# Performance work log

Measured on AMD Instinct MI355X. Metric: run time of the kernel, lower is better.

## Reference

```python
"""Two layers of a bidirectional hybrid encoder trunk (Griffin-style gated parallel token mixers).

Each layer computes:
  h = RMSNorm(x)
  one combined input projection h @ w_in, whose columns are partitioned into
    A: windowed GQA (8 q heads, 2 kv heads, |i-j| <= 128, learned per-head sink logit, QK-norm + RoPE)
    B: bidirectional order-2 Hyena (v, x1, x2 after centred width-3 depthwise convs; implicit two-sided
       long filters from an FFN over sinusoidal position features times an exponential decay window,
       applied by FFT convolution with zero padding to 2L)
    C: differential attention (4 heads, two softmax maps per head, learned lambda, QK-norm + RoPE,
       per-head RMS sub-norm, dense over all keys in 128-query blocks)
    G: three per-channel sigmoid gate logits (one D_MODEL-wide gate per branch)
  each branch projected to D_MODEL, merged as sum_i sigmoid(G_i) * branch_i, then one output projection
  x = x + merged @ w_out
  x = x + SwiGLU(RMSNorm(x))
Inputs: x (BATCH, SEQ, D_MODEL) float32 plus per-layer parameters stacked along a leading DEPTH axis.
Output: (BATCH, SEQ, D_MODEL).
"""
import math
import jax
import jax.numpy as jnp
from jax import lax

D_MODEL = 1024
BATCH = 8
SEQ = 2048
DEPTH = 2

HEAD_DIM = 64
ROPE_THETA = 10000.0
RMS_EPS = 1e-6
NEG_INF = -1e30
BLOCK = 128

A_Q_HEADS = 8
A_KV_HEADS = 2
A_GROUP = A_Q_HEADS // A_KV_HEADS
WINDOW = 128
A_Q_WIDTH = A_Q_HEADS * HEAD_DIM
A_KV_WIDTH = A_KV_HEADS * HEAD_DIM

HY_WIDTH = D_MODEL // 2
HY_ORDER = 2
HY_DIRS = 2
HY_SHORT = 3
HY_BANDS = 16
HY_POS_DIM = 1 + 2 * HY_BANDS
HY_FILTER_HIDDEN = 64
HY_DECAY_TARGET = 1e-2
HY_FAST_PCT = 0.3
HY_SLOW_PCT = 1.5

C_HEADS = 4
C_WIDTH = C_HEADS * 2 * HEAD_DIM

N_BRANCH = 3
IN_SIZES = (A_Q_WIDTH, A_KV_WIDTH, A_KV_WIDTH, (HY_ORDER + 1) * HY_WIDTH, C_WIDTH, C_WIDTH, C_WIDTH, N_BRANCH * D_MODEL)
IN_COLS = sum(IN_SIZES)
IN_SPLITS = tuple(sum(IN_SIZES[:i + 1]) for i in range(len(IN_SIZES) - 1))

D_FF = -(-8 * D_MODEL // (3 * 256)) * 256


def rms_norm(x, g):
    xf = x.astype(jnp.float32)
    y = xf * lax.rsqrt(jnp.mean(xf * xf, axis=-1, keepdims=True) + RMS_EPS)
    return (y * g.astype(jnp.float32)).astype(x.dtype)


def rope_tables(seq):
    pos = jnp.arange(seq, dtype=jnp.float32)
    inv = ROPE_THETA ** (-jnp.arange(0, HEAD_DIM, 2, dtype=jnp.float32) / HEAD_DIM)
    ang = pos[:, None] * inv[None, :]
    return jnp.cos(ang), jnp.sin(ang)


def apply_rope(x, cos, sin):
    c = cos[None, :, None, :].astype(x.dtype)
    s = sin[None, :, None, :].astype(x.dtype)
    x1, x2 = jnp.split(x, 2, axis=-1)
    return jnp.concatenate([x1 * c - x2 * s, x2 * c + x1 * s], axis=-1)


def window_attention(q, k, v, sink):
    B, S = q.shape[0], q.shape[1]
    nb = S // BLOCK
    span = BLOCK + 2 * WINDOW
    qb = q.reshape(B, nb, BLOCK, A_KV_HEADS, A_GROUP, HEAD_DIM)
    pad = ((0, 0), (WINDOW, WINDOW), (0, 0), (0, 0))
    kp = jnp.pad(k, pad)
    vp = jnp.pad(v, pad)
    idx = jnp.arange(nb)[:, None] * BLOCK + jnp.arange(span)[None, :]
    kb = kp[:, idx]
    vb = vp[:, idx]
    s = jnp.einsum('bnqhgd,bnkhd->bnhgqk', qb, kb).astype(jnp.float32) / math.sqrt(HEAD_DIM)
    q_pos = jnp.arange(nb)[:, None] * BLOCK + jnp.arange(BLOCK)[None, :]
    k_pos = idx - WINDOW
    dist = k_pos[:, None, :] - q_pos[:, :, None]
    valid = (jnp.abs(dist) <= WINDOW) & (k_pos[:, None, :] >= 0) & (k_pos[:, None, :] < S)
    s = jnp.where(valid[None, :, None, None], s, NEG_INF)
    sink_b = jnp.broadcast_to(sink.astype(jnp.float32).reshape(A_KV_HEADS, A_GROUP)[None, None, :, :, None, None], s.shape[:-1] + (1,))
    p = jax.nn.softmax(jnp.concatenate([s, sink_b], axis=-1), axis=-1)[..., :-1]
    o = jnp.einsum('bnhgqk,bnkhd->bnqhgd', p.astype(v.dtype), vb)
    return o.reshape(B, S, A_Q_HEADS * HEAD_DIM)


def diff_attention(q, k, v, lam):
    B, S = q.shape[0], q.shape[1]
    nb = S // BLOCK
    qb = q.reshape(B, nb, BLOCK, C_HEADS, 2, HEAD_DIM).transpose(1, 0, 3, 4, 2, 5)
    kt = k.transpose(0, 2, 3, 1, 4)
    vt = v.transpose(0, 2, 1, 3)

    def one_block(qblk):
        s = jnp.einsum('bhcqd,bhckd->bhcqk', qblk, kt).astype(jnp.float32) / math.sqrt(HEAD_DIM)
        p = jax.nn.softmax(s, axis=-1)
        a = p[:, :, 0] - lam * p[:, :, 1]
        return jnp.einsum('bhqk,bhkd->bhqd', a.astype(v.dtype), vt)

    o = lax.map(one_block, qb)
    return o.transpose(1, 0, 3, 2, 4).reshape(B, S, C_HEADS, 2 * HEAD_DIM)


def short_conv(u, w, b):
    L = u.shape[1]
    up = jnp.pad(u, ((0, 0), (1, 1), (0, 0)))
    return up[:, :L] * w[0] + up[:, 1:L + 1] * w[1] + up[:, 2:] * w[2] + b


def hyena_filters(L, w1, b1, f1, w2, b2, f2, w3):
    f32 = jnp.float32
    pos = jnp.arange(L, dtype=f32)
    t = pos / max(L - 1, 1)
    bands = jnp.arange(1, HY_BANDS + 1, dtype=f32)
    ang = 2.0 * math.pi * pos[:, None] * bands[None, :] / L
    z = jnp.concatenate([t[:, None], jnp.cos(ang), jnp.sin(ang)], axis=-1)
    h = jnp.sin(f1.astype(f32) * (z @ w1.astype(f32) + b1.astype(f32)))
    h = jnp.sin(f2.astype(f32) * (h @ w2.astype(f32) + b2.astype(f32)))
    h = (h @ w3.astype(f32)).reshape(L, HY_ORDER, HY_DIRS, HY_WIDTH)
    min_decay = math.log(HY_DECAY_TARGET) / HY_SLOW_PCT
    max_decay = math.log(HY_DECAY_TARGET) / HY_FAST_PCT
    deltas = jnp.abs(jnp.linspace(min_decay, max_decay, HY_WIDTH, dtype=f32))
    decay = jnp.exp(-t[:, None] * deltas[None, :])
    h = h * decay[:, None, None, :]
    fwd, bwd = h[:, :, 0], h[:, :, 1]
    c = jnp.concatenate([fwd[:1] + bwd[:1], fwd[1:], jnp.zeros_like(fwd[:1]), bwd[1:][::-1]], axis=0)
    return c * lax.rsqrt(jnp.sum(c * c, axis=0, keepdims=True) + RMS_EPS)


def fft_conv(u, cf):
    L = u.shape[1]
    U = jnp.fft.rfft(u.astype(jnp.float32), n=2 * L, axis=1)
    y = jnp.fft.irfft(U * cf[None], n=2 * L, axis=1)[:, :L]
    return y.astype(u.dtype)


def hyena_branch(u, conv_w, conv_b, w1, b1, f1, w2, b2, f2, w3, hy_d):
    L = u.shape[1]
    u = short_conv(u, conv_w, conv_b)
    v, x1, x2 = jnp.split(u, 3, axis=-1)
    cf = jnp.fft.rfft(hyena_filters(L, w1, b1, f1, w2, b2, f2, w3), axis=0)
    z = x1 * (fft_conv(v, cf[:, 0]) + hy_d[0] * v)
    z = x2 * (fft_conv(z, cf[:, 1]) + hy_d[1] * z)
    return z


def setup_inputs(seed: int = 0) -> dict:
    key = jax.random.key(seed)
    ks = jax.random.split(key, 40)

    def nrm(i, shape, scale):
        return jax.random.normal(ks[i], shape, dtype=jnp.float32) * scale

    def gain(i, shape):
        return 1.0 + nrm(i, shape, 0.05)

    L = DEPTH
    return {
        'x': nrm(0, (BATCH, SEQ, D_MODEL), 1.0),
        'norm1_g': gain(1, (L, D_MODEL)),
        'w_in': nrm(2, (L, D_MODEL, IN_COLS), D_MODEL ** -0.5),
        'sink_a': nrm(3, (L, A_Q_HEADS), 0.5),
        'qn_a': gain(4, (L, HEAD_DIM)),
        'kn_a': gain(5, (L, HEAD_DIM)),
        'conv_w': nrm(6, (L, HY_SHORT, (HY_ORDER + 1) * HY_WIDTH), 0.6),
        'conv_b': nrm(7, (L, (HY_ORDER + 1) * HY_WIDTH), 0.01),
        'filt_w1': nrm(8, (L, HY_POS_DIM, HY_FILTER_HIDDEN), HY_POS_DIM ** -0.5),
        'filt_b1': nrm(9, (L, HY_FILTER_HIDDEN), 0.1),
        'filt_f1': gain(10, (L, HY_FILTER_HIDDEN)),
        'filt_w2': nrm(11, (L, HY_FILTER_HIDDEN, HY_FILTER_HIDDEN), HY_FILTER_HIDDEN ** -0.5),
        'filt_b2': nrm(12, (L, HY_FILTER_HIDDEN), 0.1),
        'filt_f2': gain(13, (L, HY_FILTER_HIDDEN)),
        'filt_w3': nrm(14, (L, HY_FILTER_HIDDEN, HY_ORDER * HY_DIRS * HY_WIDTH), HY_FILTER_HIDDEN ** -0.5),
        'hy_d': nrm(15, (L, HY_ORDER, HY_WIDTH), 0.1),
        'qn_c': gain(16, (L, HEAD_DIM)),
        'kn_c': gain(17, (L, HEAD_DIM)),
        'lam_q1': nrm(18, (L, HEAD_DIM), 0.1),
        'lam_k1': nrm(19, (L, HEAD_DIM), 0.1),
        'lam_q2': nrm(20, (L, HEAD_DIM), 0.1),
        'lam_k2': nrm(21, (L, HEAD_DIM), 0.1),
        'subln_c': gain(22, (L, 2 * HEAD_DIM)),
        'w_oa': nrm(23, (L, A_Q_WIDTH, D_MODEL), A_Q_WIDTH ** -0.5),
        'w_ob': nrm(24, (L, HY_WIDTH, D_MODEL), HY_WIDTH ** -0.5),
        'w_oc': nrm(25, (L, C_WIDTH, D_MODEL), C_WIDTH ** -0.5),
        'w_out': nrm(26, (L, D_MODEL, D_MODEL), D_MODEL ** -0.5),
        'norm2_g': gain(27, (L, D_MODEL)),
        'ffn_w1': nrm(28, (L, D_MODEL, D_FF), D_MODEL ** -0.5),
        'ffn_w3': nrm(29, (L, D_MODEL, D_FF), D_MODEL ** -0.5),
        'ffn_w2': nrm(30, (L, D_FF, D_MODEL), D_FF ** -0.5),
    }


def reference(x, norm1_g, w_in, sink_a, qn_a, kn_a, conv_w, conv_b, filt_w1, filt_b1, filt_f1, filt_w2, filt_b2, filt_f2, filt_w3, hy_d, qn_c, kn_c, lam_q1, lam_k1, lam_q2, lam_k2, subln_c, w_oa, w_ob, w_oc, w_out, norm2_g, ffn_w1, ffn_w3, ffn_w2):
    B, S = x.shape[0], x.shape[1]
    cos, sin = rope_tables(S)
    for l in range(DEPTH):
        h = rms_norm(x, norm1_g[l])
        proj = h @ w_in[l]
        qa, ka, va, hy_in, qc, kc, vc, gate_logits = jnp.split(proj, IN_SPLITS, axis=-1)

        qa = apply_rope(rms_norm(qa.reshape(B, S, A_Q_HEADS, HEAD_DIM), qn_a[l]), cos, sin)
        ka = apply_rope(rms_norm(ka.reshape(B, S, A_KV_HEADS, HEAD_DIM), kn_a[l]), cos, sin)
        va = va.reshape(B, S, A_KV_HEADS, HEAD_DIM)
        out_a = window_attention(qa, ka, va, sink_a[l])

        out_b = hyena_branch(hy_in, conv_w[l], conv_b[l], filt_w1[l], filt_b1[l], filt_f1[l], filt_w2[l], filt_b2[l], filt_f2[l], filt_w3[l], hy_d[l])

        lambda_init = 0.8 - 0.6 * math.exp(-0.3 * l)
        lam = (jnp.exp(jnp.sum(lam_q1[l].astype(jnp.float32) * lam_k1[l].astype(jnp.float32)))
               - jnp.exp(jnp.sum(lam_q2[l].astype(jnp.float32) * lam_k2[l].astype(jnp.float32)))
               + lambda_init)
        qc = apply_rope(rms_norm(qc.reshape(B, S, 2 * C_HEADS, HEAD_DIM), qn_c[l]), cos, sin).reshape(B, S, C_HEADS, 2, HEAD_DIM)
        kc = apply_rope(rms_norm(kc.reshape(B, S, 2 * C_HEADS, HEAD_DIM), kn_c[l]), cos, sin).reshape(B, S, C_HEADS, 2, HEAD_DIM)
        vc = vc.reshape(B, S, C_HEADS, 2 * HEAD_DIM)
        out_c = diff_attention(qc, kc, vc, lam)
        out_c = (rms_norm(out_c, subln_c[l]) * (1.0 - lambda_init)).reshape(B, S, C_WIDTH)

        g = jax.nn.sigmoid(gate_logits.astype(jnp.float32)).reshape(B, S, N_BRANCH, D_MODEL).astype(x.dtype)
        merged = (g[:, :, 0] * (out_a @ w_oa[l])
                  + g[:, :, 1] * (out_b @ w_ob[l])
                  + g[:, :, 2] * (out_c @ w_oc[l]))
        x = x + merged @ w_out[l]

        h2 = rms_norm(x, norm2_g[l])
        x = x + (jax.nn.silu(h2 @ ffn_w1[l]) * (h2 @ ffn_w3[l])) @ ffn_w2[l]
    return x
```

## Files before the change

kernel.hip:

```cpp
#include <hip/hip_runtime.h>
#include <hip/hip_cooperative_groups.h>
#include <cstdint>
#include <cstdio>
namespace cg = cooperative_groups;

#define LAS __attribute__((address_space(3)))
typedef unsigned short bf16_t;
typedef short bf16x8 __attribute__((ext_vector_type(8)));
typedef short s16x4 __attribute__((ext_vector_type(4)));
typedef float f32x2 __attribute__((ext_vector_type(2)));
typedef float f32x4 __attribute__((ext_vector_type(4)));
typedef float f32x16 __attribute__((ext_vector_type(16)));
typedef unsigned u32x2 __attribute__((ext_vector_type(2)));
typedef unsigned u32x4 __attribute__((ext_vector_type(4)));
typedef __bf16 bf16x2_t __attribute__((ext_vector_type(2)));

constexpr int DM = 1024, NBATCH = 8, SEQ = 2048, MTOK = NBATCH * SEQ, DEPTH = 2;
constexpr int INC = 6912, NMAIN = 3840, DFF = 2816;
constexpr float RMS_EPS = 1e-6f;
constexpr float LOG2E = 1.4426950408889634f;
constexpr float QSCALE = 0.125f * LOG2E;
constexpr int NTHREADS = 512;
constexpr int LDS_BYTES = 147456;

constexpr size_t MiB = 1u << 20;
constexpr size_t WS_CTL = 0;
constexpr size_t CTL_ROWSSA = 0;
constexpr size_t CTL_ROWSSB = 128 * 1024;
constexpr size_t CTL_COS = 256 * 1024;
constexpr size_t CTL_SIN = 512 * 1024;
constexpr size_t CTL_LAM = 768 * 1024;
constexpr size_t CTL_TW = 768 * 1024 + 256;
constexpr size_t CTL_H2 = 1 * MiB;
constexpr size_t CTL_BAR = 2 * MiB;
constexpr size_t CTL_BAR_BYTES = 32768;
constexpr int LDS_BARST = LDS_BYTES - 64;
constexpr size_t WS_W = 4 * MiB;
constexpr size_t W_IN = WS_W;
constexpr size_t W_OA = W_IN + (size_t)INC * DM * 2;
constexpr size_t W_OUT = W_OA + 3 * (size_t)DM * 512 * 2;
constexpr size_t W_13 = W_OUT + (size_t)DM * DM * 2;
constexpr size_t W_2 = W_13 + (size_t)2 * DFF * DM * 2;
constexpr size_t WS_XB = 39 * MiB;
constexpr size_t WS_QA = 71 * MiB;
constexpr size_t WS_OB = 87 * MiB;
constexpr size_t WS_QC = 103 * MiB;
constexpr size_t WS_G = 119 * MiB;
constexpr size_t G_KA = WS_G, G_VA = WS_G + 4 * MiB, G_HY = WS_G + 8 * MiB, G_KC = WS_G + 56 * MiB, G_VC = WS_G + 72 * MiB;
constexpr size_t WS_S = 207 * MiB;
constexpr size_t WS_XB8 = 239 * MiB;
constexpr size_t CTL_FCTA = 3 * MiB + 512 * 1024;
constexpr size_t WS_ROWSSA = 2 * MiB + 512 * 1024;
constexpr size_t WS_ROWSSB = 3 * MiB;
constexpr size_t WS_END = 255 * MiB;
constexpr int CTLW_GWMAX = 4096;
static_assert(W_2 + (size_t)DM * DFF * 2 <= WS_XB, "weights fit");

struct Params {
    const float* in[31];
    float* out;
    unsigned char* ws;
    int lo, hi, coop, pad;
};
enum { I_X = 0, I_N1G, I_WIN, I_SINK, I_QNA, I_KNA, I_CONVW, I_CONVB, I_FW1, I_FB1, I_FF1, I_FW2, I_FB2, I_FF2, I_FW3, I_HYD, I_QNC, I_KNC, I_LQ1, I_LK1, I_LQ2, I_LK2, I_SUBLN,
       I_WOA, I_WOB, I_WOC, I_WOUT, I_N2G, I_FFW1, I_FFW3, I_FFW2 };

__device__ __forceinline__ unsigned pk2(float lo, float hi) { f32x2 v = {lo, hi}; bf16x2_t b = __builtin_convertvector(v, bf16x2_t); return __builtin_bit_cast(unsigned, b); }
__device__ __forceinline__ float bf2f(unsigned short b) { return __uint_as_float(((unsigned)b) << 16); }
__device__ __forceinline__ float bflo(unsigned w) { return __uint_as_float(w << 16); }
__device__ __forceinline__ float bfhi(unsigned w) { return __uint_as_float(w & 0xffff0000u); }
__device__ __forceinline__ unsigned short f2bf(float f) { return (unsigned short)(pk2(f, 0.f) & 0xffffu); }
__device__ __forceinline__ size_t opaque_zero() { unsigned z = 0; asm volatile("" : "+s"(z)); return (size_t)z; }
__device__ __forceinline__ float wave_sum(float v) {
#pragma unroll
    for (int o = 1; o < 64; o <<= 1) v += __shfl_xor(v, o);
    return v;
}
__device__ __forceinline__ void rows_rstd8(const float* rowss, int row0, float (&rs)[8]) {
    f32x4 q[8];
#pragma unroll
    for (int k = 0; k < 8; ++k) q[k] = *(const f32x4*)(rowss + (size_t)(row0 + (k >> 2) * 128 + (k & 3) * 16) * 4);
#pragma unroll
    for (int k = 0; k < 8; ++k) rs[k] = rsqrtf(((q[k][0] + q[k][1]) + (q[k][2] + q[k][3])) * (1.f / DM) + RMS_EPS);
}
__device__ __forceinline__ void rows_rstd8_lds(LAS const float* p, int fr, float (&rs)[8]) {
    f32x4 q[8];
#pragma unroll
// ... 326 lines not shown
            for (int m = 0; m < 4; ++m) {
                const int row = u.pm * 256 + ai * 128 + wr * 64 + m * 16 + fr;
                float ss = 0.f;
#pragma unroll
                for (int bj = 0; bj < 2; ++bj) {
                    const size_t off = (size_t)row * DM + u.pn * 256 + bj * 128 + wc * 32 + 8 * fq;
                    const u32x4 xo = *(const u32x4*)(xb + off);
                    const f32x4 a0 = acc[ai][bj][m][0], a1 = acc[ai][bj][m][1];
                    float xn[8] = {bflo(xo.x) + a0[0], bfhi(xo.x) + a0[1], bflo(xo.y) + a0[2], bfhi(xo.y) + a0[3], bflo(xo.z) + a1[0], bfhi(xo.z) + a1[1], bflo(xo.w) + a1[2], bfhi(xo.w) + a1[3]};
                    if (FINAL) {
                        *(f32x4*)(xout + off) = (f32x4){xn[0], xn[1], xn[2], xn[3]}; *(f32x4*)(xout + off + 4) = (f32x4){xn[4], xn[5], xn[6], xn[7]};
                    } else {
                        u32x4 w; w.x = pk2(xn[0], xn[1]); w.y = pk2(xn[2], xn[3]); w.z = pk2(xn[4], xn[5]); w.w = pk2(xn[6], xn[7]);
                        *(u32x4*)(xb + off) = w;
                        const float r[8] = {bflo(w.x), bfhi(w.x), bflo(w.y), bfhi(w.y), bflo(w.z), bfhi(w.z), bflo(w.w), bfhi(w.w)};
#pragma unroll
                        for (int i = 0; i < 8; ++i) ss += r[i] * r[i];
                    }
                }
                if (!FINAL) { ss += __shfl_xor(ss, 16); ss += __shfl_xor(ss, 32); if (fq == 0) red[(ai * 128 + wr * 64 + m * 16 + fr) * 4 + wc] = ss; }
            }
        if (!FINAL) {
            asm volatile("s_waitcnt lgkmcnt(0)" ::: "memory"); __builtin_amdgcn_s_barrier(); asm volatile("" ::: "memory");
            if (tid < 256) { const f32x4 p = *(const LAS f32x4*)(red + tid * 4); rowss[(size_t)(u.pm * 256 + tid) * 4 + u.pn] = (p[0] + p[1]) + (p[2] + p[3]); }
            asm volatile("s_waitcnt lgkmcnt(0)" ::: "memory"); __builtin_amdgcn_s_barrier(); asm volatile("" ::: "memory");
        }
        return false;
    }
};

struct EpiSwiGLU {
    static constexpr bool PERM = true, RS_LDS = true;
    LAS const float* rsl;
    const float* rowss; bf16_t* act; bool dry;
    __device__ __forceinline__ bool operator()(pg8::Acc& acc, const pg8::Unit& u, int wr, int wc, int fr, int fq) const {
        if (dry) return false;
        float rs8[8]; rows_rstd8_lds(rsl, fr, rs8);
#pragma unroll
        for (int ai = 0; ai < 2; ++ai) {
            if (u.half == 2 - ai) continue;
#pragma unroll
            for (int m = 0; m < 4; ++m) {
                const int row = u.pm * 256 + ai * 128 + wr * 64 + m * 16 + fr;
                const float rstd = rs8[ai * 4 + m];
                float o[8];
#pragma unroll
                for (int n = 0; n < 2; ++n)
#pragma unroll
                    for (int i = 0; i < 4; ++i) {
                        const float a = acc[ai][0][m][n][i] * rstd, b = acc[ai][1][m][n][i] * rstd;
                        o[4 * n + i] = a * __builtin_amdgcn_rcpf(1.f + __builtin_amdgcn_exp2f(-a * LOG2E)) * b;
                    }
                u32x4 w; w.x = pk2(o[0], o[1]); w.y = pk2(o[2], o[3]); w.z = pk2(o[4], o[5]); w.w = pk2(o[6], o[7]);
                *(u32x4*)(act + (size_t)row * DFF + u.pn * 128 + wc * 32 + 8 * fq) = w;
            }
        }
        return false;
    }
};

#define XB_TMO      128
#define XB_XCNT(j)  (256  + 64 * (j))
#define XB_XSUB(j)  (1280 + 64 * (j))
#define XB_XGEN(j)  (2304 + 64 * (j))
#define XB_TOP      3328
#define XB_TOPGEN   3392
#define XCD_BAR_WORDS 3456
#define XB_SPIN_CAP (1u << 18)
__device__ __forceinline__ unsigned xb_ld(unsigned* p)              { return __hip_atomic_load(p, __ATOMIC_RELAXED, __HIP_MEMORY_SCOPE_AGENT); }
__device__ __forceinline__ unsigned xb_add(unsigned* p, unsigned v) { return __hip_atomic_fetch_add(p, v, __ATOMIC_RELAXED, __HIP_MEMORY_SCOPE_AGENT); }
__device__ __forceinline__ unsigned xb_xcc_id() { return (unsigned)__builtin_amdgcn_s_getreg((3 << 11) | 20) & 0xFu; }
#define XB_SPIN(cond, bar) do { unsigned _sp = 0; while (cond) { __builtin_amdgcn_s_sleep(1); \
    if ((++_sp & 255u) == 0u) { if (xb_ld(&(bar)[XB_TMO])) break; if (_sp > XB_SPIN_CAP) { atomicAdd(&(bar)[XB_TMO], 1u); break; } } } } while (0)
struct XcdBarrier { unsigned* bar; unsigned x; volatile LAS unsigned* st; };
__device__ __forceinline__ XcdBarrier xcd_barrier_post(unsigned* bar, volatile LAS unsigned* st) {
    XcdBarrier b; b.bar = bar; b.x = xb_xcc_id(); b.st = st;
    if (threadIdx.x == 0) (void)xb_add(&bar[XB_XCNT(b.x)], 1u);
    return b;
}
__device__ __forceinline__ void xcd_barrier_complete(unsigned* bar, unsigned x, unsigned& nloc, unsigned& nx) {
    const unsigned G = gridDim.x * gridDim.y * gridDim.z;
    unsigned sum, cnt, mine, sp = 0u;
    for (;;) {
        sum = 0u; cnt = 0u; mine = 0u;
#pragma unroll
// ... 10 lines not shown
    if (threadIdx.x == 0) {
        unsigned* bar = b.bar;
        __builtin_amdgcn_s_waitcnt(0);
        unsigned nloc = b.st[0], nx = b.st[1];
        if (nloc == 0u) { xcd_barrier_complete(bar, b.x, nloc, nx); b.st[0] = nloc; b.st[1] = nx; }
        const unsigned old = xb_add(&bar[XB_XSUB(b.x)], 1u);
        const unsigned gen = old / nloc;
        if (old + 1u == (gen + 1u) * nloc) {
            __builtin_amdgcn_fence(__ATOMIC_RELEASE, "agent");
            asm volatile("s_waitcnt vmcnt(0)" ::: "memory");
            const unsigned og = xb_add(&bar[XB_TOP], 1u);
            const unsigned tg = og / nx;
            if (og + 1u == (tg + 1u) * nx) xb_add(&bar[XB_TOPGEN], 1u);
            else XB_SPIN(xb_ld(&bar[XB_TOPGEN]) == tg, bar);
            __builtin_amdgcn_fence(__ATOMIC_ACQUIRE, "agent");
            xb_add(&bar[XB_XGEN(b.x)], 1u);
            asm volatile("s_waitcnt vmcnt(0)" ::: "memory");
        } else {
            XB_SPIN(xb_ld(&bar[XB_XGEN(b.x)]) == gen, bar);
            __builtin_amdgcn_fence(__ATOMIC_ACQUIRE, "agent");
            asm volatile("s_waitcnt vmcnt(0)" ::: "memory");
        }
    }
    __syncthreads();
}

struct Frame {
    LAS unsigned char* lds;
    int tid, lane, wave, G, bid;
    bool dry;
    const Params* P;
};

__device__ __forceinline__ void transpose_item(const float* W, int N, int k0, int n0, bf16_t* WT, int K, int drow_lo, int drow_hi, const float* gain, LAS float* scr, int lane) {
#pragma unroll
    for (int h = 0; h < 2; ++h) {
        f32x4 v[8];
#pragma unroll
        for (int i = 0; i < 8; ++i) { const int kk = 4 * (8 * h + i) + (lane >> 4); v[i] = __builtin_nontemporal_load((const f32x4*)(W + (size_t)(k0 + kk) * N + n0 + 4 * (lane & 15))); }
#pragma unroll
        for (int i = 0; i < 8; ++i) { const int kk = 4 * (8 * h + i) + (lane >> 4); f32x4 w = v[i]; if (gain) w = w * gain[k0 + kk];
            LAS float* d = scr + kk * 65 + 4 * (lane & 15); d[0] = w[0]; d[1] = w[1]; d[2] = w[2]; d[3] = w[3]; }
    }
    asm volatile("s_waitcnt lgkmcnt(0)" ::: "memory");
    const int c = lane & 7;
#pragma unroll
    for (int j = 0; j < 8; ++j) { const int n = (lane >> 3) + 8 * j; const LAS float* s = scr + (8 * c) * 65 + n;
        u32x4 o; o.x = pk2(s[0 * 65], s[1 * 65]); o.y = pk2(s[2 * 65], s[3 * 65]); o.z = pk2(s[4 * 65], s[5 * 65]); o.w = pk2(s[6 * 65], s[7 * 65]);
        const int drow = (n < 32) ? drow_lo + n : drow_hi + n - 32;
        *(u32x4*)(WT + (size_t)drow * K + k0 + 8 * c) = o; }
    asm volatile("s_waitcnt lgkmcnt(0)" ::: "memory");
}
__device__ __forceinline__ unsigned q8(float t) { return __builtin_bit_cast(unsigned, __builtin_amdgcn_fmed3f(t, -127.f, 127.f) + 12582912.f); }
__device__ __forceinline__ float absmax_item(const float* W, int N, int k0, int n0, const float* gain, int lane) {
    float mx = 0.f;
#pragma unroll
    for (int h = 0; h < 2; ++h) {
        f32x4 v[8];
#pragma unroll
        for (int i = 0; i < 8; ++i) { const int kk = 4 * (8 * h + i) + (lane >> 4); v[i] = *(const f32x4*)(W + (size_t)(k0 + kk) * N + n0 + 4 * (lane & 15)); }
#pragma unroll
        for (int i = 0; i < 8; ++i) { const int kk = 4 * (8 * h + i) + (lane >> 4); const float g = fabsf(gain[k0 + kk]);
            mx = fmaxf(mx, g * fmaxf(fmaxf(fabsf(v[i][0]), fabsf(v[i][1])), fmaxf(fabsf(v[i][2]), fabsf(v[i][3])))); }
    }
#pragma unroll
    for (int o = 32; o > 0; o >>= 1) mx = fmaxf(mx, __shfl_xor(mx, o));
    return mx;
}
__device__ __forceinline__ void transpose_item_i8(const float* W, int N, int k0, int n0, unsigned char* WT8, int K, int drow0, const float* gain, float scale, LAS float* scr, int lane) {
#pragma unroll
    for (int h = 0; h < 2; ++h) {
        f32x4 v[8];
#pragma unroll
        for (int i = 0; i < 8; ++i) { const int kk = 4 * (8 * h + i) + (lane >> 4); v[i] = __builtin_nontemporal_load((const f32x4*)(W + (size_t)(k0 + kk) * N + n0 + 4 * (lane & 15))); }
#pragma unroll
        for (int i = 0; i < 8; ++i) { const int kk = 4 * (8 * h + i) + (lane >> 4); const f32x4 w = v[i] * (gain[k0 + kk] * scale);
            LAS float* d = scr + kk * 65 + 4 * (lane & 15); d[0] = w[0]; d[1] = w[1]; d[2] = w[2]; d[3] = w[3]; }
    }
    asm volatile("s_waitcnt lgkmcnt(0)" ::: "memory");
    const int c = lane & 7;
#pragma unroll
    for (int j = 0; j < 8; ++j) { const int n = (lane >> 3) + 8 * j; const LAS float* s = scr + (8 * c) * 65 + n;
        const unsigned lo = pack_b0(q8(s[0 * 65]), q8(s[1 * 65]), q8(s[2 * 65]), q8(s[3 * 65])), hi = pack_b0(q8(s[4 * 65]), q8(s[5 * 65]), q8(s[6 * 65]), q8(s[7 * 65]));
        *(u32x2*)(WT8 + (size_t)(drow0 + n) * K + k0 + 8 * c) = (u32x2){lo, hi}; }
// ... 5 lines not shown
    if (g < 12) return 640 + 64 * (g - 10);
    if (g < 20) return 2304 + 64 * (g - 12);
    if (g < 28) return 2816 + 64 * (g - 20);
    if (g < 36) return 3328 + 64 * (g - 28);
    return 768 + 64 * (g - 36);
}
__device__ __forceinline__ void p0_weights(const Frame& F, int l) {
    const Params& P = *F.P;
    LAS float* scr = (LAS float*)(F.lds + F.wave * 16640);
    const int gw = F.bid * 8 + F.wave, NGW = F.G * 8;
    unsigned char* ws = P.ws + opaque_zero();
    const float* w_in = P.in[I_WIN] + (size_t)l * DM * INC;
    const float* n1g = P.in[I_N1G] + l * DM; const float* n2g = P.in[I_N2G] + l * DM;
    constexpr int N1 = 60 * 16, N2 = 48 * 16, N3 = 3 * 128, N4 = 256, N5 = 2 * 44 * 16, N6 = 44 * 16;
    constexpr int NIT = N1 + N2 + N3 + N4 + N5 + N6;
    for (int it = gw; it < NIT; it += NGW) {
        int r = it;
        if (r < N1) { const int g = r / 16, kb = r % 16; const int d0 = 256 * (g >> 2) + 32 * (g & 3);
            transpose_item(w_in, INC, 64 * kb, inproj_base(g), (bf16_t*)(ws + W_IN), DM, d0, d0 + 128, n1g, scr, F.lane); continue; }
        r -= N1;
        if (r < N2) { const int cb = r / 16, kb = r % 16;
            const float mx = absmax_item(w_in, INC, 64 * kb, NMAIN + 64 * cb, n1g, F.lane);
            if (F.lane == 0) atomicMax((unsigned*)(ws + CTL_BAR) + CTLW_GWMAX + 16 * l, __builtin_bit_cast(unsigned, mx)); continue; }
        r -= N2;
        if (r < N3) { const int w = r / 128, q = r % 128, cb = q / 8, kb = q % 8;
            const float* src = P.in[I_WOA + w] + (size_t)l * 512 * DM;
            transpose_item(src, DM, 64 * kb, 64 * cb, (bf16_t*)(ws + W_OA) + (size_t)w * DM * 512, 512, 64 * cb, 64 * cb + 32, nullptr, scr, F.lane); continue; }
        r -= N3;
        if (r < N4) { const int cb = r / 16, kb = r % 16;
            transpose_item(P.in[I_WOUT] + (size_t)l * DM * DM, DM, 64 * kb, 64 * cb, (bf16_t*)(ws + W_OUT), DM, 64 * cb, 64 * cb + 32, nullptr, scr, F.lane); continue; }
        r -= N4;
        if (r < N5) { const int which = r / (44 * 16), q = r % (44 * 16), cb = q / 16, kb = q % 16; const int c = 64 * cb;
            const float* src = P.in[which ? I_FFW3 : I_FFW1] + (size_t)l * DM * DFF; const int d0 = 256 * (c >> 7) + 128 * which + (c & 127);
            transpose_item(src, DFF, 64 * kb, c, (bf16_t*)(ws + W_13), DM, d0, d0 + 32, n2g, scr, F.lane); continue; }
        r -= N5;
        { const int cb = r / 44, kb = r % 44;
            transpose_item(P.in[I_FFW2] + (size_t)l * DFF * DM, DM, 64 * kb, 64 * cb, (bf16_t*)(ws + W_2), DFF, 64 * cb, 64 * cb + 32, nullptr, scr, F.lane); }
    }
}
__device__ __forceinline__ void p0_misc(const Frame& F) {
    const Params& P = *F.P;
    unsigned char* ws = P.ws + opaque_zero();
    const int gw = F.bid * 8 + F.wave, NGW = F.G * 8, lane = F.lane;
    const int gt = F.bid * NTHREADS + F.tid, NGT = F.G * NTHREADS;
    float* rowssA = (float*)(ws + WS_ROWSSA);
    const float* x = P.in[I_X]; bf16_t* xb = (bf16_t*)(ws + WS_XB);
    for (int m = gw; m < MTOK; m += NGW) {
        const f32x4* xr = (const f32x4*)(x + (size_t)m * DM) + lane;
        float s = 0.f; f32x4 v[4];
#pragma unroll
        for (int j = 0; j < 4; ++j) { v[j] = __builtin_nontemporal_load(xr + 64 * j); s += v[j][0] * v[j][0] + v[j][1] * v[j][1] + v[j][2] * v[j][2] + v[j][3] * v[j][3]; }
        s = wave_sum(s);
        u32x2* o = (u32x2*)(xb + (size_t)m * DM) + lane;
#pragma unroll
        for (int j = 0; j < 4; ++j) { u32x2 w; w.x = pk2(v[j][0], v[j][1]); w.y = pk2(v[j][2], v[j][3]); o[64 * j] = w; }
        if (lane < 4) rowssA[(size_t)m * 4 + lane] = (lane == 0) ? s : 0.f;
    }
    unsigned* csT = (unsigned*)(ws + CTL_COS);
    for (int i = gt; i < SEQ * 32; i += NGT) { const int pos = i >> 5, k = i & 31;
        const double inv = exp(-(double)k / 32.0 * log(10000.0)); const double ang = (double)pos * inv;
        const _Float16 ch = (_Float16)(float)cos(ang), sh = (_Float16)(float)sin(ang);
        csT[i] = (unsigned)__builtin_bit_cast(unsigned short, ch) | ((unsigned)__builtin_bit_cast(unsigned short, sh) << 16); }
    f32x2* tw = (f32x2*)(ws + CTL_TW);
    for (int i = gt; i < 2048; i += NGT) { float s, c; sincospif(-(float)i * (1.f / 2048.f), &s, &c); tw[i] = (f32x2){c, s}; }
    { unsigned* gp = (unsigned*)(ws + CTL_SIN);
      for (int i = gt; i < DEPTH * 4 * 32; i += NGT) { const int l = i >> 7, ty = (i >> 5) & 3, d = i & 31;
          const float* gsrc = P.in[ty == 0 ? I_QNA : (ty == 1 ? I_KNA : (ty == 2 ? I_QNC : I_KNC))] + l * 64;
// ... 386 lines not shown
#pragma unroll
            for (int i = 0; i < 4; ++i) { lo[2 * i] *= bflo(pl[i]); lo[2 * i + 1] *= bfhi(pl[i]); hi[2 * i] *= bflo(ph[i]); hi[2 * i + 1] *= bfhi(ph[i]); }
        }
        res[2 * kp] = (u32x4){pk2(lo[0], lo[1]), pk2(lo[2], lo[3]), pk2(lo[4], lo[5]), pk2(lo[6], lo[7])};
        res[2 * kp + 1] = (u32x4){pk2(hi[0], hi[1]), pk2(hi[2], hi[3]), pk2(hi[4], hi[5]), pk2(hi[6], hi[7])};
    }
    if (MODE == 2) {
#pragma unroll
        for (int i = 0; i < 8; ++i) {
            u32x4 w;
#pragma unroll
            for (int kp = 0; kp < 4; ++kp) {
                const unsigned a = res[2 * kp][i >> 1], c = res[2 * kp + 1][i >> 1];
                w[kp] = (i & 1) ? ((a >> 16) | (c & 0xffff0000u)) : ((a & 0xffffu) | (c << 16));
            }
            *(u32x4*)(outp + ((size_t)(b0 + b) * SEQ + t0 + i) * 512 + c0) = w;
        }
    } else {
#pragma unroll
        for (int k = 0; k < 8; ++k) *(LAS u32x4*)(lds + HM_STG + hm_addr(k, b, t0)) = res[k];
    }
    __syncthreads();
}
__device__ __forceinline__ void p2_gate_prep(const Frame& F, int l) {
    const Params& P = *F.P; unsigned char* ws = P.ws + opaque_zero();
    const int gw = F.bid * 8 + F.wave, NGW = F.G * 8, lane = F.lane;
    LAS float* scr = (LAS float*)(F.lds + F.wave * 16640);
    const float wmax = __builtin_bit_cast(float, ((const unsigned*)(ws + CTL_BAR))[CTLW_GWMAX + 16 * l]);
    const float wscale = wmax > 0.f ? 127.f / wmax : 0.f;
    const float* w_in = P.in[I_WIN] + (size_t)l * DM * INC; const float* n1g = P.in[I_N1G] + l * DM;
    for (int it = gw; it < 48 * 16; it += NGW) { const int cb = it / 16, kb = it % 16;
        transpose_item_i8(w_in, INC, 64 * kb, NMAIN + 64 * cb, ws + W_IN + (size_t)NMAIN * DM * 2, DM, 64 * cb, n1g, wscale, scr, lane); }
}
__device__ __forceinline__ void gate_rows_i8(const Frame& F, int wv, int nw) {
    const Params& P = *F.P; unsigned char* ws = P.ws + opaque_zero(); const int lane = F.lane;
    const float* rowss = (const float*)(ws + WS_ROWSSA); float* fct = (float*)(ws + CTL_FCTA);
    for (int m0 = wv; m0 < MTOK; m0 += 4 * nw) {
        u32x4 v[4][2];
#pragma unroll
        for (int r = 0; r < 4; ++r) { const int m = m0 + r * nw; if (m < MTOK) { const u32x4* xr = (const u32x4*)(ws + WS_XB + (size_t)m * DM * 2) + lane; v[r][0] = xr[0]; v[r][1] = xr[64]; } }
#pragma unroll
        for (int r = 0; r < 4; ++r) { const int m = m0 + r * nw; if (m < MTOK) {
            float f[16];
#pragma unroll
            for (int h = 0; h < 2; ++h) { const u32x4 w = v[r][h]; f[8 * h + 0] = bflo(w.x); f[8 * h + 1] = bfhi(w.x); f[8 * h + 2] = bflo(w.y); f[8 * h + 3] = bfhi(w.y);
                f[8 * h + 4] = bflo(w.z); f[8 * h + 5] = bfhi(w.z); f[8 * h + 6] = bflo(w.w); f[8 * h + 7] = bfhi(w.w); }
            float mx = 0.f;
#pragma unroll
            for (int e = 0; e < 16; ++e) mx = fmaxf(mx, fabsf(f[e]));
#pragma unroll
            for (int o = 32; o > 0; o >>= 1) mx = fmaxf(mx, __shfl_xor(mx, o));
            const float sc = mx > 0.f ? 127.f / mx : 0.f;
            u32x2* o8 = (u32x2*)(ws + WS_XB8 + (size_t)m * DM) + lane;
#pragma unroll
            for (int h = 0; h < 2; ++h)
                o8[64 * h] = (u32x2){pack_b0(q8(f[8 * h] * sc), q8(f[8 * h + 1] * sc), q8(f[8 * h + 2] * sc), q8(f[8 * h + 3] * sc)), pack_b0(q8(f[8 * h + 4] * sc), q8(f[8 * h + 5] * sc), q8(f[8 * h + 6] * sc), q8(f[8 * h + 7] * sc))};
            if (lane == 0) { const f32x4 q = *(const f32x4*)(rowss + (size_t)m * 4);
                *(f32x4*)(fct + (size_t)m * 4) = (f32x4){rsqrtf(((q[0] + q[1]) + (q[2] + q[3])) * (1.f / DM) + RMS_EPS) * mx * (1.f / 127.f), 0.f, 0.f, 0.f}; }
        } }
    }
}
__device__ __forceinline__ void hyena_phase(const Frame& F, int l) {
    const Params& P = *F.P; unsigned char* ws = P.ws + opaque_zero(); const int tid = F.tid;
    LAS unsigned char* lds = F.lds;
    hm_init_tables(lds, tid);
    const bf16_t* HY = (const bf16_t*)(ws + G_HY); bf16_t* OB = (bf16_t*)(ws + WS_OB);
    const f32x2* spec = (const f32x2*)(ws + WS_S);
    const float* cw = P.in[I_CONVW] + (size_t)l * 3 * 1536; const float* cb = P.in[I_CONVB] + (size_t)l * 1536;
    for (int it = F.bid; it < 256; it += F.G) {
        const int combo = (it & 7) * 4 + (it >> 6), bp = combo >> 3, cg = (combo & 7) * 8 + ((it >> 3) & 7), b0 = 2 * bp, c0 = 8 * cg;
        hm_elem_pass<0>(F, lds, HY, b0, c0, cw, cb, nullptr, c0);
        hm_conv_wave(lds, F.lane, F.wave, spec + (size_t)(c0 + F.wave) * 4096);
        __syncthreads();
        hm_elem_pass<1>(F, lds, HY, b0, 512 + c0, cw, cb, nullptr, c0);
        hm_conv_wave(lds, F.lane, F.wave, spec + (size_t)(512 + c0 + F.wave) * 4096);
        __syncthreads();
        hm_elem_pass<2>(F, lds, HY, b0, 1024 + c0, cw, cb, OB, c0);
    }
}

template <int KW, int DV, bool WINDOW>
__device__ __forceinline__ void attn_core(LAS unsigned char* lds, int tid, const bf16_t* Qg, int ldq, const bf16_t* Kb, int ldk, const bf16_t* Vb, int ldv,
                                          int q0, int t_lo, int t_hi, float m_init, float l_init, int kcol, f32x16 (&o)[DV / 32], float& m_out, float& l_out) {
    constexpr int KSTR = (KW + 8) * 2, VSTR = (DV == 128) ? 320 : 192, KCH = KW / 8, VCH = DV / 8, NK = 64 * KCH / NTHREADS, NV = 64 * VCH / NTHREADS;
    constexpr int KBUF = 64 * KSTR, VBUF = 64 * VSTR, VOFF = 2 * KBUF;
    const int lane = tid & 63, wave = tid >> 6, w4 = wave & 3, r32 = lane & 31, h = lane >> 5;
    const int qrow = q0 + 32 * w4 + r32;
    bf16x8 qf[4];
#pragma unroll
    for (int ds = 0; ds < 4; ++ds) qf[ds] = *(const bf16x8*)(Qg + (size_t)qrow * ldq + 16 * ds + 8 * h);
#pragma unroll
    for (int db = 0; db < DV / 32; ++db)
// ... 167 lines not shown
            attn_core<64, 64, true>(F.lds, tid, QA + rb * 512 + qh * 64, 512, KA + rb * 128 + kvh * 64, 128, VA + rb * 128 + kvh * 64, 128,
                                    q0, t_lo, t_hi, sink[qh] * LOG2E, (h == 0) ? 1.f : 0.f, 0, o, m, lsum);
            lsum += __shfl_xor(lsum, 32);
            const float inv = 1.f / lsum;
            const int qrow = q0 + 32 * w4 + r32;
            bf16_t* op = OA + (rb + qrow) * 512 + qh * 64;
            if (!F.dry)
#pragma unroll
            for (int db = 0; db < 2; ++db)
#pragma unroll
                for (int rp = 0; rp < 2; ++rp) {
                    u32x2 w[2];
#pragma unroll
                    for (int k = 0; k < 2; ++k) { const int rq = 2 * rp + k;
                        w[k].x = pk2(o[db][4 * rq] * inv, o[db][4 * rq + 1] * inv); w[k].y = pk2(o[db][4 * rq + 2] * inv, o[db][4 * rq + 3] * inv); }
                    { auto r = __builtin_amdgcn_permlane32_swap(w[0].x, w[1].x, false, false); w[0].x = r[0]; w[1].x = r[1]; }
                    { auto r = __builtin_amdgcn_permlane32_swap(w[0].y, w[1].y, false, false); w[0].y = r[0]; w[1].y = r[1]; }
                    *(u32x4*)(op + 32 * db + 16 * rp + 8 * h) = (u32x4){w[0].x, w[0].y, w[1].x, w[1].y};
                }
        }
    }
}

__device__ __forceinline__ void p1_inproj(const Frame& F, int l) {
    const Params& P = *F.P; unsigned char* ws = P.ws + opaque_zero();
    pg8::Gemm g{(const bf16_t*)(ws + WS_XB), (const bf16_t*)(ws + W_IN), MTOK, NMAIN, DM, 0, 0};
    pg8::StaticOrder S; S.init(MTOK, NMAIN, F.G, F.bid);
    EpiInProj E{nullptr, (const float*)(ws + WS_ROWSSA), (const unsigned*)(ws + CTL_COS), (const unsigned*)(ws + CTL_SIN) + l * 128,
                (bf16_t*)(ws + WS_QA), (bf16_t*)(ws + G_KA), (bf16_t*)(ws + G_VA), (bf16_t*)(ws + WS_QC), (bf16_t*)(ws + G_KC), (bf16_t*)(ws + G_VC), (bf16_t*)(ws + G_HY)};
    pg8::Acc acc;
    {
        const int U = (MTOK / 256) * (NMAIN / 256), R = (U + F.G - 1) / F.G; int ns = R * F.G - U, si = F.bid - (F.G - ns);
        if (ns == 0) { ns = F.G; si = F.bid; }
        if (si >= 0) gate_rows_i8(F, si * 8 + F.wave, ns * 8);
        __syncthreads();
    }
    pg8::gemm_phase<EpiInProj, pg8::StaticOrder, true, true, true>(F.lds, F.tid, g, S, E, acc);
}
__device__ __forceinline__ void p3_merge(const Frame& F, int l) {
    const Params& P = *F.P; unsigned char* ws = P.ws + opaque_zero();
    pg8::ChainOrder3 S; S.S.init(MTOK, DM, F.G, F.bid);
    {
        pg8::Gemm g{(const bf16_t*)(ws + WS_XB8), (const bf16_t*)(ws + W_IN + (size_t)NMAIN * DM * 2), MTOK, DM, DM, 0, (size_t)DM * DM};
        EpiGate E{nullptr, F.tid, (const float*)(ws + CTL_FCTA), __builtin_bit_cast(float, ((const unsigned*)(ws + CTL_BAR))[CTLW_GWMAX + 16 * l]) * (1.f / 127.f), (u32x4*)(ws + WS_G)};
        pg8::Acc acc;
        pg8::gemm_phase<EpiGate, pg8::ChainOrder3, true, true, true, false, true>(F.lds, F.tid, g, S, E, acc);
    }
    {
        pg8::Gemm g{(const bf16_t*)(ws + WS_QA), (const bf16_t*)(ws + W_OA), MTOK, DM, 512, (size_t)16 * MiB, (size_t)DM * 512 * 2};
        EpiMerge E{F.tid, (const u32x4*)(ws + WS_G), (bf16_t*)(ws + WS_S)};
        pg8::Acc acc;
        pg8::gemm_phase<EpiMerge, pg8::ChainOrder3, true, true, true>(F.lds, F.tid, g, S, E, acc);
    }
}
__device__ __forceinline__ void p4_wout(const Frame& F, int l) {
    const Params& P = *F.P; unsigned char* ws = P.ws + opaque_zero();
    pg8::Gemm g{(const bf16_t*)(ws + WS_S), (const bf16_t*)(ws + W_OUT), MTOK, DM, DM, 0, 0};
    pg8::StaticOrder S; S.init(MTOK, DM, F.G, F.bid);
    EpiResid<false> E{(bf16_t*)(ws + WS_XB), P.out, (float*)(ws + WS_ROWSSB), F.dry, (LAS float*)(F.lds + pg8::STAGE_BYTES), F.tid};
    pg8::Acc acc;
    pg8::gemm_phase<EpiResid<false>, pg8::StaticOrder, true, true, true>(F.lds, F.tid, g, S, E, acc);
}
__device__ __forceinline__ void p5_ffn_up(const Frame& F, int l) {
    const Params& P = *F.P; unsigned char* ws = P.ws + opaque_zero();
    pg8::Gemm g{(const bf16_t*)(ws + WS_XB), (const bf16_t*)(ws + W_13), MTOK, 2 * DFF, DM, 0, 0};
    pg8::TailSplitOrder S; S.init(MTOK, 2 * DFF, F.G, F.bid);
    EpiSwiGLU E{nullptr, (const float*)(ws + WS_ROWSSB), (bf16_t*)(ws + WS_G), F.dry && (P.pad == 12)};
    pg8::Acc acc;
    pg8::gemm_phase<EpiSwiGLU, pg8::TailSplitOrder, true, true, true, true>(F.lds, F.tid, g, S, E, acc);
}
template <int L> __device__ __forceinline__ void p6_ffn_down(const Frame& F) {
    const Params& P = *F.P; unsigned char* ws = P.ws + opaque_zero();
    pg8::Gemm g{(const bf16_t*)(ws + WS_G), (const bf16_t*)(ws + W_2), MTOK, DM, DFF, 0, 0};
    pg8::StaticOrder S; S.init(MTOK, DM, F.G, F.bid);
    constexpr bool FINAL = (L + 1 >= DEPTH);
    EpiResid<FINAL> E{(bf16_t*)(ws + WS_XB), P.out, (float*)(ws + WS_ROWSSA), F.dry, (LAS float*)(F.lds + pg8::STAGE_BYTES), F.tid};
    pg8::Acc acc;
    pg8::gemm_phase<EpiResid<FINAL>, pg8::StaticOrder, true, true, true>(F.lds, F.tid, g, S, E, acc);
}

constexpr int PH_PER_LAYER = 7, NPHASE = PH_PER_LAYER * DEPTH;
#define PH_IN(k) (P.lo <= (k) && (k) < P.hi)
#define PH_FRAME() do { int t_ = threadIdx.x; asm volatile("" : "+v"(t_)); F.tid = t_; F.lane = t_ & 63; F.wave = __builtin_amdgcn_readfirstlane(t_ >> 6); \
                        int b_ = blockIdx.x; asm volatile("" : "+s"(b_)); F.bid = b_; } while (0)
#define PH_SEAM(k) do { if (PH_IN(k) && PH_IN((k) + 1)) { if (P.coop) { xcd_barrier(xbar); if (P.pad == 11) xcd_barrier(xbar); } } __syncthreads(); } while (0)
#define PH_RUN(code, call) do { const int nrep_ = (P.pad == (code)) ? 2 : 1; for (int rep_ = 0; rep_ < nrep_; ++rep_) { PH_FRAME(); F.dry = (rep_ + 1 < nrep_); call; __syncthreads(); } } while (0)
template <int L> __device__ __forceinline__ void run_layer(Frame& F, const Params& P, cg::grid_group& grid, const XcdBarrier& xbar) {
    constexpr int B = PH_PER_LAYER * L;
    if (PH_IN(B + 0)) { PH_RUN(1, (p0_weights(F, L), (L == 0 ? p0_misc(F) : (void)0))); }
    PH_SEAM(B + 0);
    if (PH_IN(B + 1)) { PH_RUN(2, spectra_phase(F, L)); PH_RUN(3, p1_inproj(F, L)); }
    PH_SEAM(B + 1);
    if (PH_IN(B + 2)) { PH_RUN(13, p2_gate_prep(F, L)); PH_RUN(4, hyena_phase(F, L)); PH_RUN(5, attn_phase<0>(F, L)); PH_RUN(6, attn_phase<1>(F, L)); }
    PH_SEAM(B + 2);
    if (PH_IN(B + 3)) { PH_RUN(7, p3_merge(F, L)); }
    PH_SEAM(B + 3);
    if (PH_IN(B + 4)) { PH_RUN(8, p4_wout(F, L)); }
    PH_SEAM(B + 4);
    if (PH_IN(B + 5)) { PH_RUN((P.pad == 12 ? 12 : 9), p5_ffn_up(F, L)); }
    PH_SEAM(B + 5);
    if (PH_IN(B + 6)) { PH_RUN(10, p6_ffn_down<L>(F)); }
    PH_SEAM(B + 6);
}
__global__ void __launch_bounds__(NTHREADS, 2) mega_fwd(Params P) {
    extern __shared__ __attribute__((aligned(16))) unsigned char lds_raw[];
    cg::grid_group grid = cg::this_grid();
    Frame F;
    F.lds = (LAS unsigned char*)lds_raw;
    F.G = gridDim.x; F.P = &P;
    volatile LAS unsigned* bst = (volatile LAS unsigned*)(F.lds + LDS_BARST);
    if (threadIdx.x < 4) bst[threadIdx.x] = 0u;
    __syncthreads();
    XcdBarrier xbar; xbar.bar = (unsigned*)(P.ws + CTL_BAR); xbar.x = 0; xbar.st = bst;
    if (P.coop) xbar = xcd_barrier_post((unsigned*)(P.ws + CTL_BAR), bst);
    if (P.coop == 2) grid.sync();
    run_layer<0>(F, P, grid, xbar);
    run_layer<1>(F, P, grid, xbar);
}

#ifndef PROBE_CODE
#define PROBE_CODE 0
#endif
#ifndef N_LAUNCH_MODE
#define N_LAUNCH_MODE 1
#endif
extern "C" void kernel_launch(void* const* d_in, const int* in_sizes, int n_in, void* d_out, int out_size, void* d_ws, size_t ws_size, hipStream_t stream) {
    static int grid = 0;
    if (grid == 0) {
        int dev = 0, cus = 0, per_cu = 0;
        if (hipGetDevice(&dev) != hipSuccess || hipDeviceGetAttribute(&cus, hipDeviceAttributeMultiprocessorCount, dev) != hipSuccess) { fprintf(stderr, "kernel_launch: device query failed\n"); grid = -1; return; }
        if (hipFuncSetAttribute((const void*)mega_fwd, hipFuncAttributeMaxDynamicSharedMemorySize, LDS_BYTES) != hipSuccess) { fprintf(stderr, "kernel_launch: hipFuncSetAttribute failed\n"); grid = -1; return; }
        if (hipOccupancyMaxActiveBlocksPerMultiprocessor(&per_cu, (const void*)mega_fwd, NTHREADS, LDS_BYTES) != hipSuccess || per_cu < 1) { fprintf(stderr, "kernel_launch: occupancy query failed (%d)\n", per_cu); per_cu = 1; }
        (void)hipGetLastError();
        if (per_cu > 1) per_cu = 1;
        grid = cus * per_cu;
// ... 20 lines not shown
```

Before: 1.545 ms.

## Quantize FFN up-projection to int8 with per-tensor weight scale and per-row activation scale

Moves the SwiGLU up-projection GEMM from bf16 to int8. While transposing w1/w3 it records a per-layer absolute weight max with an atomic, then a new prep phase quantizes the activations per row (reusing the gate_rows_i8 path) and requantizes the bf16 weights into int8 in the W_IN region. The epilogue dequantizes the integer accumulators using the row factor times the weight scale. This aims to use higher-throughput int8 matrix ops and halve operand bytes, at the cost of an extra grid-wide phase and barrier per layer and some quantization error.

```diff
diff --git a/kernel.hip b/kernel.hip
--- a/kernel.hip
+++ b/kernel.hip
@@ -53,6 +53,7 @@
 constexpr size_t WS_ROWSSA = 2 * MiB + 512 * 1024;
 constexpr size_t WS_ROWSSB = 3 * MiB;
 constexpr size_t WS_END = 255 * MiB;
+constexpr int CTLW_W13MAX = 4096 + 256;
 constexpr int CTLW_GWMAX = 4096;
 static_assert(W_2 + (size_t)DM * DFF * 2 <= WS_XB, "weights fit");
 
@@ -445,10 +446,12 @@
 struct EpiSwiGLU {
     static constexpr bool PERM = true, RS_LDS = true;
     LAS const float* rsl;
-    const float* rowss; bf16_t* act; bool dry;
+    const float* rowss; float wk; bf16_t* act; bool dry;
     __device__ __forceinline__ bool operator()(pg8::Acc& acc, const pg8::Unit& u, int wr, int wc, int fr, int fq) const {
         if (dry) return false;
-        float rs8[8]; rows_rstd8_lds(rsl, fr, rs8);
+        float rs8[8];
+#pragma unroll
+        for (int k = 0; k < 8; ++k) rs8[k] = rsl[(k >> 2) * 256 + ((k & 3) * 16 + fr) * 4] * wk;
 #pragma unroll
         for (int ai = 0; ai < 2; ++ai) {
             if (u.half == 2 - ai) continue;
@@ -458,12 +461,14 @@
                 const float rstd = rs8[ai * 4 + m];
                 float o[8];
 #pragma unroll
-                for (int n = 0; n < 2; ++n)
+                for (int n = 0; n < 2; ++n) {
+                    const pg8::i32x4v ia = __builtin_bit_cast(pg8::i32x4v, acc[ai][0][m][n]), ib = __builtin_bit_cast(pg8::i32x4v, acc[ai][1][m][n]);
 #pragma unroll
                     for (int i = 0; i < 4; ++i) {
-                        const float a = acc[ai][0][m][n][i] * rstd, b = acc[ai][1][m][n][i] * rstd;
+                        const float a = (float)ia[i] * rstd, b = (float)ib[i] * rstd;
                         o[4 * n + i] = a * __builtin_amdgcn_rcpf(1.f + __builtin_amdgcn_exp2f(-a * LOG2E)) * b;
                     }
+                }
                 u32x4 w; w.x = pk2(o[0], o[1]); w.y = pk2(o[2], o[3]); w.z = pk2(o[4], o[5]); w.w = pk2(o[6], o[7]);
                 *(u32x4*)(act + (size_t)row * DFF + u.pn * 128 + wc * 32 + 8 * fq) = w;
             }
@@ -540,7 +545,9 @@
     const Params* P;
 };
 
-__device__ __forceinline__ void transpose_item(const float* W, int N, int k0, int n0, bf16_t* WT, int K, int drow_lo, int drow_hi, const float* gain, LAS float* scr, int lane) {
+template <bool WANTMAX = false>
+__device__ __forceinline__ float transpose_item(const float* W, int N, int k0, int n0, bf16_t* WT, int K, int drow_lo, int drow_hi, const float* gain, LAS float* scr, int lane) {
+    float mx = 0.f;
 #pragma unroll
     for (int h = 0; h < 2; ++h) {
         f32x4 v[8];
@@ -548,6 +555,7 @@
         for (int i = 0; i < 8; ++i) { const int kk = 4 * (8 * h + i) + (lane >> 4); v[i] = __builtin_nontemporal_load((const f32x4*)(W + (size_t)(k0 + kk) * N + n0 + 4 * (lane & 15))); }
 #pragma unroll
         for (int i = 0; i < 8; ++i) { const int kk = 4 * (8 * h + i) + (lane >> 4); f32x4 w = v[i]; if (gain) w = w * gain[k0 + kk];
+            if (WANTMAX) mx = fmaxf(mx, fmaxf(fmaxf(fabsf(w[0]), fabsf(w[1])), fmaxf(fabsf(w[2]), fabsf(w[3]))));
             LAS float* d = scr + kk * 65 + 4 * (lane & 15); d[0] = w[0]; d[1] = w[1]; d[2] = w[2]; d[3] = w[3]; }
     }
     asm volatile("s_waitcnt lgkmcnt(0)" ::: "memory");
@@ -558,6 +566,7 @@
         const int drow = (n < 32) ? drow_lo + n : drow_hi + n - 32;
         *(u32x4*)(WT + (size_t)drow * K + k0 + 8 * c) = o; }
     asm volatile("s_waitcnt lgkmcnt(0)" ::: "memory");
+    return mx;
 }
 __device__ __forceinline__ unsigned q8(float t) { return __builtin_bit_cast(unsigned, __builtin_amdgcn_fmed3f(t, -127.f, 127.f) + 12582912.f); }
 __device__ __forceinline__ float absmax_item(const float* W, int N, int k0, int n0, const float* gain, int lane) {
@@ -629,7 +638,10 @@
         r -= N4;
         if (r < N5) { const int which = r / (44 * 16), q = r % (44 * 16), cb = q / 16, kb = q % 16; const int c = 64 * cb;
             const float* src = P.in[which ? I_FFW3 : I_FFW1] + (size_t)l * DM * DFF; const int d0 = 256 * (c >> 7) + 128 * which + (c & 127);
-            transpose_item(src, DFF, 64 * kb, c, (bf16_t*)(ws + W_13), DM, d0, d0 + 32, n2g, scr, F.lane); continue; }
+            float mx = transpose_item<true>(src, DFF, 64 * kb, c, (bf16_t*)(ws + W_13), DM, d0, d0 + 32, n2g, scr, F.lane);
+#pragma unroll
+            for (int o = 32; o > 0; o >>= 1) mx = fmaxf(mx, __shfl_xor(mx, o));
+            if (F.lane == 0) atomicMax((unsigned*)(ws + CTL_BAR) + CTLW_W13MAX + 16 * l, __builtin_bit_cast(unsigned, mx)); continue; }
         r -= N5;
         { const int cb = r / 44, kb = r % 44;
             transpose_item(P.in[I_FFW2] + (size_t)l * DFF * DM, DM, 64 * kb, 64 * cb, (bf16_t*)(ws + W_2), DFF, 64 * cb, 64 * cb + 32, nullptr, scr, F.lane); }
@@ -1082,9 +1094,9 @@
     for (int it = gw; it < 48 * 16; it += NGW) { const int cb = it / 16, kb = it % 16;
         transpose_item_i8(w_in, INC, 64 * kb, NMAIN + 64 * cb, ws + W_IN + (size_t)NMAIN * DM * 2, DM, 64 * cb, n1g, wscale, scr, lane); }
 }
-__device__ __forceinline__ void gate_rows_i8(const Frame& F, int wv, int nw) {
+__device__ __forceinline__ void gate_rows_i8(const Frame& F, int wv, int nw, size_t rowss_off) {
     const Params& P = *F.P; unsigned char* ws = P.ws + opaque_zero(); const int lane = F.lane;
-    const float* rowss = (const float*)(ws + WS_ROWSSA); float* fct = (float*)(ws + CTL_FCTA);
+    const float* rowss = (const float*)(ws + rowss_off); float* fct = (float*)(ws + CTL_FCTA);
     for (int m0 = wv; m0 < MTOK; m0 += 4 * nw) {
         u32x4 v[4][2];
 #pragma unroll
@@ -1108,6 +1120,24 @@
             if (lane == 0) { const f32x4 q = *(const f32x4*)(rowss + (size_t)m * 4);
                 *(f32x4*)(fct + (size_t)m * 4) = (f32x4){rsqrtf(((q[0] + q[1]) + (q[2] + q[3])) * (1.f / DM) + RMS_EPS) * mx * (1.f / 127.f), 0.f, 0.f, 0.f}; }
         } }
+    }
+}
+__device__ __forceinline__ void p5_prep(const Frame& F, int l) {
+    const Params& P = *F.P; unsigned char* ws = P.ws + opaque_zero();
+    gate_rows_i8(F, F.bid * 8 + F.wave, F.G * 8, WS_ROWSSB);
+    const float wmax = __builtin_bit_cast(float, ((const unsigned*)(ws + CTL_BAR))[CTLW_W13MAX + 16 * l]);
+    const float sc = wmax > 0.f ? 127.f / wmax : 0.f;
+    const u32x4* src = (const u32x4*)(ws + W_13); u32x2* dst = (u32x2*)(ws + W_IN);
+    const int gt = F.bid * NTHREADS + F.tid, NGT = F.G * NTHREADS;
+    constexpr int TOT = 2 * DFF * DM / 8;
+    for (int i0 = gt; i0 < TOT; i0 += 4 * NGT) {
+        u32x4 v[4];
+#pragma unroll
+        for (int j = 0; j < 4; ++j) { const int i = i0 + j * NGT; if (i < TOT) v[j] = src[i]; }
+#pragma unroll
+        for (int j = 0; j < 4; ++j) { const int i = i0 + j * NGT; if (i < TOT) {
+            const u32x4 w = v[j];
+            dst[i] = (u32x2){pack_b0(q8(bflo(w.x) * sc), q8(bfhi(w.x) * sc), q8(bflo(w.y) * sc), q8(bfhi(w.y) * sc)), pack_b0(q8(bflo(w.z) * sc), q8(bfhi(w.z) * sc), q8(bflo(w.w) * sc), q8(bfhi(w.w) * sc))}; } }
     }
 }
 __device__ __forceinline__ void hyena_phase(const Frame& F, int l) {
@@ -1341,7 +1371,7 @@
     {
         const int U = (MTOK / 256) * (NMAIN / 256), R = (U + F.G - 1) / F.G; int ns = R * F.G - U, si = F.bid - (F.G - ns);
         if (ns == 0) { ns = F.G; si = F.bid; }
-        if (si >= 0) gate_rows_i8(F, si * 8 + F.wave, ns * 8);
+        if (si >= 0) gate_rows_i8(F, si * 8 + F.wave, ns * 8, WS_ROWSSA);
         __syncthreads();
     }
     pg8::gemm_phase<EpiInProj, pg8::StaticOrder, true, true, true>(F.lds, F.tid, g, S, E, acc);
@@ -1372,11 +1402,11 @@
 }
 __device__ __forceinline__ void p5_ffn_up(const Frame& F, int l) {
     const Params& P = *F.P; unsigned char* ws = P.ws + opaque_zero();
-    pg8::Gemm g{(const bf16_t*)(ws + WS_XB), (const bf16_t*)(ws + W_13), MTOK, 2 * DFF, DM, 0, 0};
+    pg8::Gemm g{(const bf16_t*)(ws + WS_XB8), (const bf16_t*)(ws + W_IN), MTOK, 2 * DFF, DM, 0, 0};
     pg8::TailSplitOrder S; S.init(MTOK, 2 * DFF, F.G, F.bid);
-    EpiSwiGLU E{nullptr, (const float*)(ws + WS_ROWSSB), (bf16_t*)(ws + WS_G), F.dry && (P.pad == 12)};
+    EpiSwiGLU E{nullptr, (const float*)(ws + CTL_FCTA), __builtin_bit_cast(float, ((const unsigned*)(ws + CTL_BAR))[CTLW_W13MAX + 16 * l]) * (1.f / 127.f), (bf16_t*)(ws + WS_G), F.dry && (P.pad == 12)};
     pg8::Acc acc;
-    pg8::gemm_phase<EpiSwiGLU, pg8::TailSplitOrder, true, true, true, true>(F.lds, F.tid, g, S, E, acc);
+    pg8::gemm_phase<EpiSwiGLU, pg8::TailSplitOrder, true, true, true, true, true>(F.lds, F.tid, g, S, E, acc);
 }
 template <int L> __device__ __forceinline__ void p6_ffn_down(const Frame& F) {
     const Params& P = *F.P; unsigned char* ws = P.ws + opaque_zero();
@@ -1388,7 +1418,7 @@
     pg8::gemm_phase<EpiResid<FINAL>, pg8::StaticOrder, true, true, true>(F.lds, F.tid, g, S, E, acc);
 }
 
-constexpr int PH_PER_LAYER = 7, NPHASE = PH_PER_LAYER * DEPTH;
+constexpr int PH_PER_LAYER = 8, NPHASE = PH_PER_LAYER * DEPTH;
 #define PH_IN(k) (P.lo <= (k) && (k) < P.hi)
 #define PH_FRAME() do { int t_ = threadIdx.x; asm volatile("" : "+v"(t_)); F.tid = t_; F.lane = t_ & 63; F.wave = __builtin_amdgcn_readfirstlane(t_ >> 6); \
                         int b_ = blockIdx.x; asm volatile("" : "+s"(b_)); F.bid = b_; } while (0)
@@ -1406,10 +1436,12 @@
     PH_SEAM(B + 3);
     if (PH_IN(B + 4)) { PH_RUN(8, p4_wout(F, L)); }
     PH_SEAM(B + 4);
-    if (PH_IN(B + 5)) { PH_RUN((P.pad == 12 ? 12 : 9), p5_ffn_up(F, L)); }
+    if (PH_IN(B + 5)) { PH_RUN(14, p5_prep(F, L)); }
     PH_SEAM(B + 5);
-    if (PH_IN(B + 6)) { PH_RUN(10, p6_ffn_down<L>(F)); }
+    if (PH_IN(B + 6)) { PH_RUN((P.pad == 12 ? 12 : 9), p5_ffn_up(F, L)); }
     PH_SEAM(B + 6);
+    if (PH_IN(B + 7)) { PH_RUN(10, p6_ffn_down<L>(F)); }
+    PH_SEAM(B + 7);
 }
 __global__ void __launch_bounds__(NTHREADS, 2) mega_fwd(Params P) {
     extern __shared__ __attribute__((aligned(16))) unsigned char lds_raw[];
```

New measurement: 1.470 ms. 1.05x faster.
